# Performance work log

Measured on AMD Instinct MI355X. Metric: run time of the kernel, lower is better.

## Reference

```python
import jax, jax.numpy as jnp
from jax import lax
import numpy as np

D_MODEL = 1024
BATCH = 2
SEQ = 8192
DEPTH = 2

LRU_WIDTH = D_MODEL
LRU_BLOCKS = 16
LRU_BW = LRU_WIDTH // LRU_BLOCKS
CONV_W = 4
LRU_C = 8.0
DIL_PATTERNS = ((128, 1), (512, 4), (2048, 16))
N_GROUPS = 3
HEADS_PER_GROUP = 8
HEAD_DIM = 64
ATT_WIDTH = N_GROUPS * HEADS_PER_GROUP * HEAD_DIM
ATT_OUT = HEADS_PER_GROUP * HEAD_DIM
BAND_BLK = 128
ROPE_THETA = 10000.0
GLA_HEADS = 4
GLA_DK = D_MODEL // 2 // GLA_HEADS
GLA_DV = D_MODEL // GLA_HEADS
GLA_KW = GLA_HEADS * GLA_DK
GLA_VW = GLA_HEADS * GLA_DV
GLA_RANK = 16
GLA_NORMALIZER = 16.0
GLA_CHUNK = 64
N_BRANCH = 3
EPS = 1e-6
IN_SIZES = (LRU_WIDTH, LRU_WIDTH, ATT_WIDTH, ATT_WIDTH, ATT_WIDTH, ATT_OUT,
            GLA_KW, GLA_KW, GLA_VW, GLA_VW, N_BRANCH * D_MODEL)
N_IN = sum(IN_SIZES)


def rmsnorm(x, g):
    xf = x.astype(jnp.float32)
    y = xf * lax.rsqrt(jnp.mean(xf * xf, axis=-1, keepdims=True) + EPS)
    return (y * g.astype(jnp.float32)).astype(x.dtype)


def rope(x, pos):
    half = x.shape[-1] // 2
    inv = ROPE_THETA ** (-(jnp.arange(half, dtype=jnp.float32) / half))
    ang = pos.astype(jnp.float32)[:, :, None] * inv
    ang = ang.reshape(ang.shape[:2] + (1,) * (x.ndim - 3) + (half,))
    cos, sin = jnp.cos(ang), jnp.sin(ang)
    xf = x.astype(jnp.float32)
    x1, x2 = xf[..., :half], xf[..., half:]
    return jnp.concatenate([x1 * cos - x2 * sin, x2 * cos + x1 * sin], axis=-1).astype(x.dtype)


def causal_dwconv(x, w, b):
    K = w.shape[0]
    S = x.shape[1]
    xp = jnp.pad(x, ((0, 0), (K - 1, 0), (0, 0)))
    y = b + xp[:, 0:S] * w[0]
    for k in range(1, K):
        y = y + xp[:, k:k + S] * w[k]
    return y


def rg_lru(x, w_a, b_a, w_x, b_x, lam):
    B, S, W = x.shape
    xf = x.astype(jnp.float32)
    xb = xf.reshape(B, S, LRU_BLOCKS, LRU_BW)
    r = jax.nn.sigmoid(jnp.einsum('bsnj,njk->bsnk', xb, w_a.astype(jnp.float32)).reshape(B, S, W) + b_a)
    i = jax.nn.sigmoid(jnp.einsum('bsnj,njk->bsnk', xb, w_x.astype(jnp.float32)).reshape(B, S, W) + b_x)
    log_a = -LRU_C * r * jax.nn.softplus(-lam.astype(jnp.float32))
    a = jnp.exp(log_a)
    u = jnp.sqrt(-jnp.expm1(2.0 * log_a)) * (i * xf)

    def combine(e1, e2):
        a1, b1 = e1
        a2, b2 = e2
        return a1 * a2, a2 * b1 + b2

    _, h = lax.associative_scan(combine, (a, u), axis=1)
    return h.astype(x.dtype)


def dilated_group(q, k, v, window, dil):
    B, S, H, dh = q.shape
    span = window // dil
    unit = dil * BAND_BLK
    pad = (-S) % unit
    L = (S + pad) // dil
    nb = L // BAND_BLK

    def to_blocks(t):
        t = jnp.pad(t, ((0, 0), (0, pad), (0, 0), (0, 0)))
        t = t.reshape(B, L, dil, H, dh).transpose(0, 2, 1, 3, 4)
        return t.reshape(B, dil, nb, BAND_BLK, H, dh)

    def band_keys(t):
        prev = jnp.pad(t, ((0, 0), (0, 0), (1, 0), (0, 0), (0, 0), (0, 0)))[:, :, :-1]
        return jnp.concatenate([prev, t], axis=3)

    qb = to_blocks(q)
    kc = band_keys(to_blocks(k))
    vc = band_keys(to_blocks(v)).astype(jnp.float32)
    s = jnp.einsum('bdnqhe,bdnkhe->bdnhqk', qb, kc, preferred_element_type=jnp.float32)
    qi = jnp.arange(BAND_BLK)[:, None]
    kj = jnp.arange(2 * BAND_BLK)[None, :]
    rel = qi + BAND_BLK - kj
    band = (rel >= 0) & (rel <= span)
    has_prev = (jnp.arange(nb) > 0)[:, None, None] | (kj >= BAND_BLK)[None]
    mask = band[None] & has_prev
    s = jnp.where(mask[:, None], s, -jnp.inf)
    m = jnp.max(s, axis=-1, keepdims=True)
    p = jnp.exp(s - m)
    l = jnp.sum(p, axis=-1, keepdims=True)
    o = jnp.einsum('bdnhqk,bdnkhe->bdnqhe', p / l, vc)
    lse = jnp.swapaxes((m + jnp.log(l))[..., 0], 3, 4)
    o = o.reshape(B, dil, L, H, dh).transpose(0, 2, 1, 3, 4).reshape(B, L * dil, H, dh)[:, :S]
    lse = lse.reshape(B, dil, L, H).transpose(0, 2, 1, 3).reshape(B, L * dil, H)[:, :S]
    return o, lse


def gla_chunked(q, k, v, log_alpha):
    B, S, H, dk = q.shape
    dv = v.shape[-1]
    C = GLA_CHUNK
    n = S // C
    f32 = jnp.float32
    q = q.astype(f32).reshape(B, n, C, H, dk) * (dk ** -0.5)
    k = k.astype(f32).reshape(B, n, C, H, dk)
    v = v.astype(f32).reshape(B, n, C, H, dv)
    b = jnp.cumsum(log_alpha.astype(f32).reshape(B, n, C, H, dk), axis=2)
    b_last = b[:, :, -1:]
    q_dec = q * jnp.exp(b)
    k_inv = k * jnp.exp(-b)
    k_end = k * jnp.exp(b_last - b)
    causal = jnp.tril(jnp.ones((C, C), dtype=bool))
    att = jnp.where(causal, jnp.einsum('bnqhk,bnshk->bnhqs', q_dec, k_inv), 0.0)
    o = jnp.einsum('bnhqs,bnshv->bnqhv', att, v)
    kv = jnp.einsum('bnshk,bnshv->nbhkv', k_end, v)
    decay = jnp.moveaxis(jnp.exp(b_last[:, :, 0]), 1, 0)

    def step(state, inp):
        dec, kv_c = inp
        return dec[..., None] * state + kv_c, state

    _, prev = lax.scan(step, jnp.zeros((B, H, dk, dv), f32), (decay, kv))
    o = o + jnp.einsum('bnqhk,nbhkv->bnqhv', q_dec, prev)
    return o.reshape(B, S, H, dv)


def hybrid_layer(x, c_act, pos, ada_w, ada_b, norm_g, w_in, conv_w, conv_b,
                 lru_wa, lru_ba, lru_wx, lru_bx, lru_lambda, qn_g, kn_g,
                 gla_a1, gla_a2, gla_ab, gla_on_g, proj_a, proj_b, proj_c, w_o):
    B, S, D = x.shape
    mod = c_act @ ada_w + ada_b
    shift, scale, gate = jnp.split(mod, 3, axis=-1)
    h = rmsnorm(x, norm_g) * (1.0 + scale[:, None]) + shift[:, None]
    z = h @ w_in
    (a_x, a_g, b_q, b_k, b_v, b_g, c_q, c_k, c_v, c_g, m_g) = jnp.split(
        z, np.cumsum(IN_SIZES)[:-1].tolist(), axis=-1)

    ya = rg_lru(causal_dwconv(a_x, conv_w, conv_b), lru_wa, lru_ba, lru_wx, lru_bx, lru_lambda)
    ya = ya * jax.nn.silu(a_g)

    shp = (B, S, N_GROUPS, HEADS_PER_GROUP, HEAD_DIM)
    q = rope(rmsnorm(b_q.reshape(shp), qn_g[:, None, :]), pos) * (HEAD_DIM ** -0.5)
    k = rope(rmsnorm(b_k.reshape(shp), kn_g[:, None, :]), pos)
    v = b_v.reshape(shp)
    outs, lses = [], []
    for g, (win, dil) in enumerate(DIL_PATTERNS):
        o_g, lse_g = dilated_group(q[:, :, g], k[:, :, g], v[:, :, g], win, dil)
        outs.append(o_g)
        lses.append(lse_g)
    wts = jax.nn.softmax(jnp.stack(lses, axis=0), axis=0)
    yb = jnp.sum(wts[..., None] * jnp.stack(outs, axis=0), axis=0)
    yb = yb.reshape(B, S, ATT_OUT).astype(x.dtype) * jax.nn.silu(b_g)

    log_alpha = jax.nn.log_sigmoid(((h @ gla_a1) @ gla_a2 + gla_ab).astype(jnp.float32)) / GLA_NORMALIZER
    yc = gla_chunked(c_q.reshape(B, S, GLA_HEADS, GLA_DK), c_k.reshape(B, S, GLA_HEADS, GLA_DK),
                     c_v.reshape(B, S, GLA_HEADS, GLA_DV), log_alpha.reshape(B, S, GLA_HEADS, GLA_DK))
    yc = rmsnorm(yc, gla_on_g).reshape(B, S, GLA_VW).astype(x.dtype) * jax.nn.silu(c_g)

    mg = jax.nn.sigmoid(m_g).reshape(B, S, N_BRANCH, D)
    merged = mg[:, :, 0] * (ya @ proj_a) + mg[:, :, 1] * (yb @ proj_b) + mg[:, :, 2] * (yc @ proj_c)
    return x + gate[:, None] * (merged @ w_o)


def setup_inputs(seed: int = 0) -> dict:
    key = jax.random.key(seed)
    ks = jax.random.split(key, 24)
    D = D_MODEL
    nrm = lambda k, shp, s: jax.random.normal(k, shp, jnp.float32) * s
    x = nrm(ks[0], (BATCH, SEQ, D), 1.0)
    c = nrm(ks[1], (BATCH, D), 1.0)
    positions = (jnp.arange(SEQ, dtype=jnp.int32)[None, :]
                 + jax.random.randint(ks[2], (BATCH, 1), 0, 4096, dtype=jnp.int32))
    ada_w = nrm(ks[3], (DEPTH, D, 3 * D), 0.2 * D ** -0.5)
    ada_b = jnp.concatenate([nrm(ks[4], (DEPTH, 2 * D), 0.02),
                             1.0 + nrm(ks[5], (DEPTH, D), 0.02)], axis=-1)
    norm_g = 1.0 + nrm(ks[6], (DEPTH, D), 0.02)
    w_in = nrm(ks[7], (DEPTH, D, N_IN), D ** -0.5)
    conv_w = nrm(ks[8], (DEPTH, CONV_W, LRU_WIDTH), CONV_W ** -0.5)
    conv_b = nrm(ks[9], (DEPTH, LRU_WIDTH), 0.02)
    lru_wa = nrm(ks[10], (DEPTH, LRU_BLOCKS, LRU_BW, LRU_BW), LRU_BW ** -0.5)
    lru_ba = nrm(ks[11], (DEPTH, LRU_WIDTH), 0.02)
    lru_wx = nrm(ks[12], (DEPTH, LRU_BLOCKS, LRU_BW, LRU_BW), LRU_BW ** -0.5)
    lru_bx = nrm(ks[13], (DEPTH, LRU_WIDTH), 0.02)
    u = jax.random.uniform(ks[14], (DEPTH, LRU_WIDTH), jnp.float32, 0.9, 0.999)
    a0 = u ** (1.0 / LRU_C)
    lru_lambda = jnp.log(a0) - jnp.log1p(-a0)
    qn_g = 1.0 + nrm(ks[15], (DEPTH, N_GROUPS, HEAD_DIM), 0.02)
    kn_g = 1.0 + nrm(ks[16], (DEPTH, N_GROUPS, HEAD_DIM), 0.02)
    gla_a1 = nrm(ks[17], (DEPTH, D, GLA_RANK), D ** -0.5)
    gla_a2 = nrm(ks[18], (DEPTH, GLA_RANK, GLA_KW), GLA_RANK ** -0.5)
    gla_ab = nrm(ks[19], (DEPTH, GLA_KW), 0.02)
    gla_on_g = 1.0 + nrm(ks[20], (DEPTH, GLA_DV), 0.02)
    proj_a = nrm(ks[21], (DEPTH, LRU_WIDTH, D), LRU_WIDTH ** -0.5)
    proj_b = nrm(ks[22], (DEPTH, ATT_OUT, D), ATT_OUT ** -0.5)
    kk = jax.random.split(ks[23], 2)
    proj_c = nrm(kk[0], (DEPTH, GLA_VW, D), GLA_VW ** -0.5)
    w_o = nrm(kk[1], (DEPTH, D, D), D ** -0.5)
    return {'x': x, 'c': c, 'positions': positions, 'ada_w': ada_w, 'ada_b': ada_b,
            'norm_g': norm_g, 'w_in': w_in, 'conv_w': conv_w, 'conv_b': conv_b,
            'lru_wa': lru_wa, 'lru_ba': lru_ba, 'lru_wx': lru_wx, 'lru_bx': lru_bx,
            'lru_lambda': lru_lambda, 'qn_g': qn_g, 'kn_g': kn_g, 'gla_a1': gla_a1,
            'gla_a2': gla_a2, 'gla_ab': gla_ab, 'gla_on_g': gla_on_g, 'proj_a': proj_a,
            'proj_b': proj_b, 'proj_c': proj_c, 'w_o': w_o}


def reference(x, c, positions, ada_w, ada_b, norm_g, w_in, conv_w, conv_b,
              lru_wa, lru_ba, lru_wx, lru_bx, lru_lambda, qn_g, kn_g,
              gla_a1, gla_a2, gla_ab, gla_on_g, proj_a, proj_b, proj_c, w_o):
    c_act = jax.nn.silu(c)
    for l in range(DEPTH):
        x = hybrid_layer(x, c_act, positions, ada_w[l], ada_b[l], norm_g[l], w_in[l],
                         conv_w[l], conv_b[l], lru_wa[l], lru_ba[l], lru_wx[l], lru_bx[l],
                         lru_lambda[l], qn_g[l], kn_g[l], gla_a1[l], gla_a2[l], gla_ab[l],
                         gla_on_g[l], proj_a[l], proj_b[l], proj_c[l], w_o[l])
    return x
```

## Files before the change

### kernel.hip

```cpp
#include <hip/hip_runtime.h>
#include <cstdio>
#include <cstdint>

#ifndef MK_SPLIT
#define MK_SPLIT 0
#endif
#ifndef REP
#define REP 0
#endif

#define LAS __attribute__((address_space(3)))
#define GAS __attribute__((address_space(1)))
#define DI __device__ __forceinline__
typedef _Float16 h16x2 __attribute__((ext_vector_type(2)));
typedef unsigned short bf16_t;
typedef short bf16x8 __attribute__((ext_vector_type(8)));
typedef short s16x4 __attribute__((ext_vector_type(4)));
typedef float f32x4 __attribute__((ext_vector_type(4)));
typedef float f32x2 __attribute__((ext_vector_type(2)));
typedef float f32x16 __attribute__((ext_vector_type(16)));
typedef unsigned u32x4 __attribute__((ext_vector_type(4)));
typedef unsigned u32x2 __attribute__((ext_vector_type(2)));
typedef __bf16 bf16x2_t __attribute__((ext_vector_type(2)));

// ... 28 lines not shown
    return v;
}
DI bf16x8 pack_step(const f32x16& x, int s) {
    u32x4 p;
    p[0] = pk2(x[8 * s + 0], x[8 * s + 1]); p[1] = pk2(x[8 * s + 2], x[8 * s + 3]);
    p[2] = pk2(x[8 * s + 4], x[8 * s + 5]); p[3] = pk2(x[8 * s + 6], x[8 * s + 7]);
    return __builtin_bit_cast(bf16x8, p);
}

namespace pg8 {
#define PG8_LAS __attribute__((address_space(3)))
constexpr int BM = 256, BK = 64, HALF = 128, HTB = HALF * BK * 2, STAGE_BYTES = 8 * HTB, NXCD = 8, WGM = 8;
__host__ __device__ __forceinline__ int lds_byte(int r, int c) { const int st = (r >> 4) * 2 + (c >> 5), rr = r & 15, cc = c & 31, ob = rr * 64 + cc * 2; return st * 1024 + (ob ^ (((ob >> 9) & 1) << 5)); }
__host__ __device__ __forceinline__ void stage_rc(int b, int& R, int& C) { const int st = b / 1024, sb = b % 1024, swz = sb ^ (((sb >> 9) & 1) << 5); R = (st >> 1) * 16 + swz / 64; C = (st & 1) * 32 + (swz % 64) / 2; }
__host__ __device__ __forceinline__ int perm32(int rho) { const int n = rho >> 4, i = rho & 15; return 8 * (i >> 2) + 4 * n + (i & 3); }
struct Unit { int pm, pn; };
struct StaticOrder {
    int nM, nN, nwg, G, c;
    __host__ __device__ void init(int M, int N, int G_, int c_) { nM = M / BM; nN = N / BM; nwg = nM * nN; G = G_; c = c_; }
    __host__ __device__ bool next(int i, Unit& u) const {
        const long L = (long)i * G + c; if (L >= nwg) return false;
        int wgid = (int)L; { const int q = nwg / NXCD, r = nwg % NXCD, xcd = wgid % NXCD, off = wgid / NXCD; wgid = (xcd < r ? xcd * (q + 1) : r * (q + 1) + (xcd - r) * q) + off; }
        const int nig = WGM * nN, gid = wgid / nig, fm = gid * WGM, gsz = (nM - fm) < WGM ? (nM - fm) : WGM;
        u.pm = fm + ((wgid % nig) % gsz); u.pn = (wgid % nig) / gsz; return true;
    }
};
struct APlain { const bf16_t* A; int lda;
    DI const char* at(int pm, int t) const { return (const char*)(A + (size_t)pm * 256 * lda + (size_t)t * 64); } };
struct ASeg3 { const bf16_t* A0; const bf16_t* A1; const bf16_t* A2; int lda;
    DI const char* at(int pm, int t) const { const bf16_t* base = t < 16 ? A0 + t * 64 : (t < 24 ? A1 + (t - 16) * 64 : A2 + (t - 24) * 64); return (const char*)(base + (size_t)pm * 256 * lda); } };

template <class Epi, class AP, class Sched>
__device__ __forceinline__ void gemm_phase(PG8_LAS unsigned char* lds, int tid, const AP ap, const bf16_t* Bt, int ldb, int K, const Sched& S, const Epi& E) {
    const int wid = __builtin_amdgcn_readfirstlane(tid >> 6), lane = tid & 63, wr = wid >> 2, wc = wid & 3, fr = lane & 15, fq = lane >> 4;
    const int nt = K / BK, lda = ap.lda;
    unsigned voffA[2], voffB[2];
#pragma unroll
    for (int i = 0; i < 2; ++i) { int R, C; stage_rc(tid * 16 + i * 8192, R, C); const int Rb = Epi::PERM ? ((R & ~31) + perm32(R & 31)) : R;
        voffA[i] = (unsigned)(R * lda + C) * 2u; voffB[i] = (unsigned)(Rb * ldb + C) * 2u; }
    const size_t kstep = (size_t)(BK * 2);
    const size_t hstepA = (size_t)HALF * lda * 2, hstepB = (size_t)HALF * ldb * 2;
    const size_t tstepB = 2 * hstepB;
    const unsigned ldsw = (unsigned)wid * 1024u;
    const int aoff = lds_byte(wr * 64 + fr, fq * 8), boff = lds_byte(wc * 32 + fr, fq * 8);
#define PG8_SA(b, h) (((b) * 2 + (h)) * HTB)
#define PG8_SB(b, h) ((4 + (b) * 2 + (h)) * HTB)
#define PG8_STAGE(bufoff, gbase, voff) do { _Pragma("unroll") for (int _i = 0; _i < 2; ++_i) \
        __builtin_amdgcn_global_load_lds((const unsigned*)((const char*)(gbase) + (voff)[_i]), (PG8_LAS unsigned*)(lds + (bufoff) + ldsw + _i * 8192), 16, 0, 0); } while (0)
#define PG8_LDA(dst, b, h) do { _Pragma("unroll") for (int m = 0; m < 4; ++m) _Pragma("unroll") for (int k = 0; k < 2; ++k) dst[m][k] = *(const PG8_LAS bf16x8*)(lds + PG8_SA(b, h) + aoff + m * 2048 + k * 1024); } while (0)
#define PG8_LDB(dst, b, h) do { _Pragma("unroll") for (int n = 0; n < 2; ++n) _Pragma("unroll") for (int k = 0; k < 2; ++k) dst[n][k] = *(const PG8_LAS bf16x8*)(lds + PG8_SB(b, h) + boff + n * 2048 + k * 1024); } while (0)
#define PG8_MMA(ai, bj, At, Bt_) do { __builtin_amdgcn_s_setprio(1); _Pragma("unroll") for (int m = 0; m < 4; ++m) _Pragma("unroll") for (int n = 0; n < 2; ++n) _Pragma("unroll") for (int k = 0; k < 2; ++k) \
        acc[ai][bj][m][n] = __builtin_amdgcn_mfma_f32_16x16x32_bf16(Bt_[n][k], At[m][k], acc[ai][bj][m][n], 0, 0, 0); __builtin_amdgcn_s_setprio(0); } while (0)
#define PG8_WAIT_V(n) asm volatile("s_waitcnt vmcnt(" #n ")" ::: "memory")
#define PG8_WAIT_L(n) asm volatile("s_waitcnt lgkmcnt(" #n ")" ::: "memory")
#define PG8_BAR __builtin_amdgcn_s_barrier()
#define PG8_SCHED __builtin_amdgcn_sched_barrier(0)
    Unit cur, nxt; int ui = 0;
    if (!S.next(0, cur)) return;
    f32x4 acc[2][2][4][2];
#pragma unroll
    for (int a = 0; a < 2; ++a)
#pragma unroll
        for (int b = 0; b < 2; ++b)
#pragma unroll
            for (int m = 0; m < 4; ++m)
#pragma unroll
                for (int n = 0; n < 2; ++n) acc[a][b][m][n] = (f32x4){0.f, 0.f, 0.f, 0.f};
    bf16x8 At[4][2], B0[2][2], B1[2][2];
    const char* cB = (const char*)Bt + (size_t)cur.pn * tstepB;
    {
        const char* cA0 = ap.at(cur.pm, 0); const char* cA1 = ap.at(cur.pm, 1);
        PG8_STAGE(PG8_SB(0, 0), cB, voffB); PG8_STAGE(PG8_SB(0, 1), cB + hstepB, voffB); PG8_STAGE(PG8_SA(0, 0), cA0, voffA); PG8_STAGE(PG8_SA(0, 1), cA0 + hstepA, voffA);
        if (wr == 1) PG8_BAR;
        PG8_WAIT_V(2); PG8_BAR;
        PG8_STAGE(PG8_SB(1, 0), cB + kstep, voffB); PG8_STAGE(PG8_SA(1, 0), cA1, voffA); PG8_STAGE(PG8_SB(1, 1), cB + hstepB + kstep, voffB);
        PG8_WAIT_V(6); PG8_BAR;
    }
    for (;;) {
        const bool has_next = S.next(ui + 1, nxt);
        const Unit nu = has_next ? nxt : cur;
        const char* nB = (const char*)Bt + (size_t)nu.pn * tstepB;
        for (int t = 0; t < nt; t += 2) {
            const bool last = (t == nt - 2);
            asm volatile("" : "+v"(voffA[0]), "+v"(voffA[1]), "+v"(voffB[0]), "+v"(voffB[1]));
            if constexpr (Epi::KHOOK) { E.khook(acc, cur, t, wr, wc, fr, fq); PG8_SCHED; }
            const char* a1 = ap.at(cur.pm, t + 1);
            const char* a2 = last ? ap.at(nu.pm, 0) : ap.at(cur.pm, t + 2);
            const char* a3 = last ? ap.at(nu.pm, 1) : ap.at(cur.pm, t + 3);
            const char* b2 = last ? nB : cB + (size_t)(t + 2) * kstep;
            const char* b3 = b2 + kstep;
            PG8_LDB(B0, 0, 0); PG8_LDB(B1, 0, 1); PG8_SCHED; PG8_LDA(At, 0, 0); PG8_STAGE(PG8_SA(1, 1), a1 + hstepA, voffA);
            PG8_WAIT_V(8); PG8_WAIT_L(0); PG8_BAR; PG8_MMA(0, 0, At, B0); PG8_MMA(0, 1, At, B1); PG8_BAR; PG8_SCHED;
            PG8_LDA(At, 0, 1); PG8_STAGE(PG8_SB(0, 0), b2, voffB); PG8_STAGE(PG8_SB(0, 1), b2 + hstepB, voffB); PG8_STAGE(PG8_SA(0, 0), a2, voffA);
            PG8_WAIT_V(8); PG8_WAIT_L(0); PG8_BAR; PG8_MMA(1, 0, At, B0); PG8_MMA(1, 1, At, B1); PG8_BAR; PG8_SCHED;
            PG8_LDB(B0, 1, 0); PG8_LDB(B1, 1, 1); PG8_SCHED; PG8_LDA(At, 1, 0); PG8_STAGE(PG8_SA(0, 1), a2 + hstepA, voffA);
            PG8_WAIT_V(8); PG8_WAIT_L(0); PG8_BAR; PG8_MMA(0, 0, At, B0); PG8_MMA(0, 1, At, B1); PG8_BAR; PG8_SCHED;
            PG8_LDA(At, 1, 1); PG8_STAGE(PG8_SB(1, 0), b3, voffB); PG8_STAGE(PG8_SB(1, 1), b3 + hstepB, voffB); PG8_STAGE(PG8_SA(1, 0), a3, voffA);
            PG8_WAIT_V(8); PG8_WAIT_L(0); PG8_BAR; PG8_MMA(1, 0, At, B0); PG8_MMA(1, 1, At, B1); PG8_BAR; PG8_SCHED;
        }
        if (wr == 0) PG8_BAR;
        E(acc, cur, wr, wc, fr, fq);
        if (!has_next) break;
#pragma unroll
        for (int a = 0; a < 2; ++a)
#pragma unroll
            for (int b = 0; b < 2; ++b)
#pragma unroll
                for (int m = 0; m < 4; ++m)
#pragma unroll
                    for (int n = 0; n < 2; ++n) acc[a][b][m][n] = (f32x4){0.f, 0.f, 0.f, 0.f};
        cur = nxt; cB = nB; ++ui;
        if (wr == 1) PG8_BAR;
    }
    PG8_WAIT_V(0);
    PG8_BAR;
#undef PG8_SA
#undef PG8_SB
#undef PG8_STAGE
#undef PG8_LDA
#undef PG8_LDB
#undef PG8_MMA
#undef PG8_WAIT_V
#undef PG8_WAIT_L
#undef PG8_BAR
#undef PG8_SCHED
}
}

constexpr size_t MiB = 1u << 20;
constexpr size_t WS_CTL = 0, CTL_ZERO_BYTES = 64 * 1024;
constexpr size_t WS_MODF = 1 * MiB;
constexpr size_t WS_MODP = WS_MODF + 64 * 1024;
constexpr size_t WS_LRUW = 2 * MiB;
constexpr size_t WS_GDEC = WS_LRUW + 256 * 1024;
constexpr size_t WS_LR   = 3 * MiB;
constexpr size_t WS_ROPE = 4 * MiB;
constexpr size_t WS_LSE  = 8 * MiB;
constexpr size_t WS_LA   = 10 * MiB;
constexpr size_t WS_LH   = 11 * MiB;
constexpr size_t WS_LC   = 12 * MiB;
constexpr size_t WS_WO   = 13 * MiB;
constexpr size_t WS_WP   = 15 * MiB;
constexpr size_t WS_WIN  = 20 * MiB;
constexpr size_t WS_H    = 46 * MiB;
constexpr size_t WS_AX   = 78 * MiB;
constexpr size_t WS_Q    = 110 * MiB;
constexpr size_t WS_K    = 158 * MiB;
constexpr size_t WS_VT   = 206 * MiB;
constexpr size_t WS_CQ   = 254 * MiB;
constexpr size_t WS_CK   = 270 * MiB;
constexpr size_t WS_CV   = 286 * MiB;
constexpr size_t WS_YA   = 318 * MiB;
constexpr size_t WS_KV   = 350 * MiB;
constexpr size_t WS_END  = 414 * MiB;
constexpr size_t WS_MG = WS_Q, WS_YB = WS_VT, WS_MERGED = WS_AX, WS_YC = WS_CV;
constexpr size_t WS_BG = WS_KV + 32 * MiB;
constexpr size_t WS_ACUM = WS_KV + 48 * MiB;

constexpr int RING_BYTES = 131072, LDSCTL_OFF = RING_BYTES, MISC_OFF = LDSCTL_OFF + 320, LDS_BYTES = 147456;
constexpr int NWAVES = 8, NTHR = 512;

typedef GAS unsigned gu32;
#define RLX_AGENT __ATOMIC_RELAXED, __HIP_MEMORY_SCOPE_AGENT
#define XB_TMO      128
#define XB_XCNT(j)  (256  + 64 * (j))
#define XB_XSUB(j)  (1280 + 64 * (j))
#define XB_XGEN(j)  (2304 + 64 * (j))
#define XB_TOP      3328
#define XB_TOPGEN   3392
#define XCD_BAR_WORDS 3456
#define XB_SPIN_CAP (1u << 18)
DI unsigned xb_ld(unsigned* p)              { return __hip_atomic_load(p, __ATOMIC_RELAXED, __HIP_MEMORY_SCOPE_AGENT); }
DI unsigned xb_add(unsigned* p, unsigned v) { return __hip_atomic_fetch_add(p, v, __ATOMIC_RELAXED, __HIP_MEMORY_SCOPE_AGENT); }
DI unsigned xb_xcc_id() { return (unsigned)__builtin_amdgcn_s_getreg((3 << 11) | 20) & 0xFu; }
#define XB_SPIN(cond, bar) do { unsigned _sp = 0; while (cond) { __builtin_amdgcn_s_sleep(1); \
// ... 9 lines not shown
    unsigned sum, cnt, mine, sp = 0u;
    for (;;) {
        sum = 0u; cnt = 0u; mine = 0u;
#pragma unroll
        for (unsigned j = 0; j < 16; ++j) { const unsigned c = xb_ld(&bar[XB_XCNT(j)]); sum += c; cnt += (c > 0u) ? 1u : 0u; mine = (j == x) ? c : mine; }
        if (sum == G) break;
        __builtin_amdgcn_s_sleep(1);
        if ((++sp & 255u) == 0u) { if (xb_ld(&bar[XB_TMO])) break; if (sp > XB_SPIN_CAP) { atomicAdd(&bar[XB_TMO], 1u); break; } }
    }
    nloc = mine > 0u ? mine : 1u; nx = cnt > 0u ? cnt : 1u;
}
DI void xcd_barrier(const XcdBarrier& b, int tid) {
    asm volatile("s_waitcnt vmcnt(0)" ::: "memory");
    __syncthreads();
    if (tid == 0) {
        unsigned* bar = b.bar;
        __builtin_amdgcn_s_waitcnt(0);
        unsigned nloc = b.st[0], nx = b.st[1];
        if (nloc == 0u) { xcd_barrier_complete(bar, b.x, nloc, nx); b.st[0] = nloc; b.st[1] = nx; }
        const unsigned old = xb_add(&bar[XB_XSUB(b.x)], 1u);
        const unsigned gen = old / nloc;
        if (old + 1u == (gen + 1u) * nloc) {
            __builtin_amdgcn_fence(__ATOMIC_RELEASE, "agent");
            asm volatile("s_waitcnt vmcnt(0)" ::: "memory");
            const unsigned og = xb_add(&bar[XB_TOP], 1u);
            const unsigned tg = og / nx;
            if (og + 1u == (tg + 1u) * nx) xb_add(&bar[XB_TOPGEN], 1u);
            else XB_SPIN(xb_ld(&bar[XB_TOPGEN]) == tg, bar);
            __builtin_amdgcn_fence(__ATOMIC_ACQUIRE, "agent");
            xb_add(&bar[XB_XGEN(b.x)], 1u);
            asm volatile("s_waitcnt vmcnt(0)" ::: "memory");
        } else {
            XB_SPIN(xb_ld(&bar[XB_XGEN(b.x)]) == gen, bar);
            __builtin_amdgcn_fence(__ATOMIC_ACQUIRE, "agent");
            asm volatile("s_waitcnt vmcnt(0)" ::: "memory");
        }
    }
    __syncthreads();
}

struct Args { const float* in[24]; float* out; unsigned char* ws; int ph_lo, ph_hi; };
#define ARGIN(A, i) ([&]() -> const float* { int _i = (i); asm volatile("" : "+s"(_i)); return (const float*)(const GAS float*)(A).in[_i]; }())
#define ARGOUT(A) ((float*)(GAS float*)(A).out)
struct Frame {
    LAS unsigned char* lds;
    int wave, vcu, G;
    GAS unsigned char* ws;
};
DI int lane_id() { int l; asm volatile("v_mbcnt_lo_u32_b32 %0, -1, 0\n\tv_mbcnt_hi_u32_b32 %0, -1, %0" : "=v"(l)); return l; }
#define FRAME_LT const int lane = lane_id(); const int tid = F.wave * 64 + lane; (void)tid; (void)lane

DI void phase_pre(const Frame& F, const Args& a) {
    FRAME_LT;
#ifndef LAYOUT_PAD
#define LAYOUT_PAD 2
#endif
    if (LAYOUT_PAD & 1) asm volatile("s_nop 0"); if (LAYOUT_PAD & 2) asm volatile("s_nop 0\n\ts_nop 0"); if (LAYOUT_PAD & 4) asm volatile("s_nop 0\n\ts_nop 0\n\ts_nop 0\n\ts_nop 0");
    const int* pos = (const int*)ARGIN(a, 2);
    h16x2* rope = (h16x2*)(F.ws + WS_ROPE);
    const int gt = F.vcu * NTHR + tid, GT = F.G * NTHR;
    for (int i = gt; i < T * 32; i += GT) {
        const int m = i >> 5, fi = i & 31;
        const float angf = (float)pos[m] * c_invf[fi];
        const double ang = (double)angf;
        const double kq = __builtin_rint(ang * 0.63661977236758134308);
        const double y = (ang - kq * 1.5707963267948966192) - kq * 6.123233995736766e-17;
        const double y2 = y * y;
        double sn = y * (1.0 + y2 * (-1.0 / 6 + y2 * (1.0 / 120 + y2 * (-1.0 / 5040 + y2 * (1.0 / 362880 + y2 * (-1.0 / 39916800 + y2 * (1.0 / 6227020800.0)))))));
        double cs = 1.0 + y2 * (-0.5 + y2 * (1.0 / 24 + y2 * (-1.0 / 720 + y2 * (1.0 / 40320 + y2 * (-1.0 / 3628800 + y2 * (1.0 / 479001600.0))))));
        const int q = ((int)kq) & 3;
        double c, s;
        if (q == 0) { c = cs; s = sn; } else if (q == 1) { c = -sn; s = cs; } else if (q == 2) { c = -cs; s = -sn; } else { c = sn; s = -cs; }
        rope[i] = (h16x2){(_Float16)(float)c, (_Float16)(float)s};
    }
    const float* cvec = ARGIN(a, 1); const float* ada_w = ARGIN(a, 3);
    float* modp = (float*)(F.ws + WS_MODP);
    for (int i = gt; i < 16 * 2 * 3072; i += GT) {
        const int j = i % 3072, l = (i / 3072) & 1, sl = i / 6144;
        float a0 = 0.f, a1 = 0.f;
        const float* w = ada_w + ((size_t)l * DM + sl * 64) * 3072 + j;
#pragma unroll 8
        for (int c = 0; c < 64; ++c) { const float wv = w[(size_t)c * 3072]; a0 += siluf_(cvec[sl * 64 + c]) * wv; a1 += siluf_(cvec[DM + sl * 64 + c]) * wv; }
        modp[((sl * 2 + l) * 2 + 0) * 3072 + j] = a0; modp[((sl * 2 + l) * 2 + 1) * 3072 + j] = a1;
    }
}

DI void convert_item(const float* Wcol, int ldw, bf16_t* drow, float scale = 1.0f) {
    float v[32];
#pragma unroll
    for (int kk = 0; kk < 32; ++kk) v[kk] = Wcol[(size_t)kk * ldw] * scale;
#pragma unroll
    for (int j = 0; j < 4; ++j) { u32x4 o; o.x = pk2(v[8 * j], v[8 * j + 1]); o.y = pk2(v[8 * j + 2], v[8 * j + 3]); o.z = pk2(v[8 * j + 4], v[8 * j + 5]); o.w = pk2(v[8 * j + 6], v[8 * j + 7]);
        *(u32x4*)(drow + 8 * j) = o; }
}
DI int win_dst_row(int n) {
    if (n < 1024) return n;
    if (n < 2048) return 8192 + (n - 1024);
    if (n < 5120) {
        const int isk = n >= 3584; const int x = n - (isk ? 3584 : 2048);
        const int tl = x >> 8, L = x & 255, wc = L >> 6, bj = (L >> 5) & 1, r = L & 31;
        return (isk ? 2560 : 1024) + tl * 256 + 128 * bj + 32 * wc + r;
    }
    if (n < 6656) return 4096 + (n - 5120);
    if (n < 7168) return 7680 + (n - 6656);
    if (n < 7680) return 5632 + (n - 7168);
    if (n < 8192) return 6144 + (n - 7680);
    if (n < 9216) return 6656 + (n - 8192);
    if (n < 10240) return 9216 + (n - 9216);
    return n;
}
// ... 51 lines not shown
        bf16_t* H = (bf16_t*)(F.ws + WS_H); float* LR = (float*)(F.ws + WS_LR);
        const int gw = F.vcu * NWAVES + F.wave, NGW = F.G * NWAVES;
        f32x4 gv[4];
#pragma unroll
        for (int j = 0; j < 4; ++j) gv[j] = *(const f32x4*)(ng + 4 * lane + 256 * j);
        f32x4 nv[4];
        if (gw < T) { const f32x4* xr = (const f32x4*)(xin + (size_t)gw * DM) + lane;
#pragma unroll
            for (int j = 0; j < 4; ++j) nv[j] = xr[64 * j]; }
        for (int m = gw; m < T; m += NGW) {
            const int b = m >> 13;
            f32x4 v[4]; float ss = 0.f;
#pragma unroll
            for (int j = 0; j < 4; ++j) { v[j] = nv[j]; ss += (v[j].x * v[j].x + v[j].y * v[j].y) + (v[j].z * v[j].z + v[j].w * v[j].w); }
            if (m + NGW < T) { const f32x4* xr = (const f32x4*)(xin + (size_t)(m + NGW) * DM) + lane;
#pragma unroll
                for (int j = 0; j < 4; ++j) nv[j] = xr[64 * j]; }
            const float rinv = 1.0f / sqrtf(wave_sum(ss, lane) * (1.f / DM) + EPS);
            float lr[16];
#pragma unroll
            for (int r = 0; r < 16; ++r) lr[r] = 0.f;
            unsigned long long* o8 = (unsigned long long*)(H + (size_t)m * DM) + lane;
#pragma unroll
            for (int j = 0; j < 4; ++j) {
                const int c0 = 4 * lane + 256 * j;
                const f32x4 scv = *(const LAS f32x4*)(sc + b * 1024 + c0), shv = *(const LAS f32x4*)(sh + b * 1024 + c0);
                f32x4 hv;
#pragma unroll
                for (int e = 0; e < 4; ++e) hv[e] = v[j][e] * rinv * gv[j][e] * (1.0f + scv[e]) + shv[e];
                o8[64 * j] = (unsigned long long)pk2(hv.x, hv.y) | ((unsigned long long)pk2(hv.z, hv.w) << 32);
#pragma unroll
                for (int r = 0; r < 16; ++r) { const f32x4 av = *(const LAS f32x4*)(a1T + r * 1024 + c0); lr[r] += (hv.x * av.x + hv.y * av.y) + (hv.z * av.z + hv.w * av.w);
                    if ((r & 3) == 3) asm volatile("" ::: "memory"); }
            }
            float a8[8], a4[4], a2[2], a1v;
            { const bool up = (lane & 32) != 0;
#pragma unroll
              for (int r = 0; r < 8; ++r) { const float keep = up ? lr[r + 8] : lr[r], send = up ? lr[r] : lr[r + 8]; a8[r] = keep + shx(send, lane, 32); } }
            { const bool up = (lane & 16) != 0;
#pragma unroll
              for (int r = 0; r < 4; ++r) { const float keep = up ? a8[r + 4] : a8[r], send = up ? a8[r] : a8[r + 4]; a4[r] = keep + shx(send, lane, 16); } }
            { const bool up = (lane & 8) != 0;
#pragma unroll
              for (int r = 0; r < 2; ++r) { const float keep = up ? a4[r + 2] : a4[r], send = up ? a4[r] : a4[r + 2]; a2[r] = keep + shx(send, lane, 8); } }
            { const bool up = (lane & 4) != 0; const float keep = up ? a2[1] : a2[0], send = up ? a2[0] : a2[1]; a1v = keep + shx(send, lane, 4); }
            a1v += shx(a1v, lane, 2); a1v += shx(a1v, lane, 1);
            if ((lane & 3) == 0) LR[(size_t)m * 16 + (lane >> 2)] = a1v;
        }
    }
}

template <int mode> struct EpiG1 {
    static constexpr bool PERM = true, KHOOK = false;
    bool dry;
    GAS unsigned char* ws; const float* qn_g; const float* kn_g;
    DI void store_plain(const f32x4 (&acc)[2][2][4][2], bf16_t* base, int ldc, int col0, int row0, float sc) const {
#pragma unroll
        for (int ai = 0; ai < 2; ++ai)
#pragma unroll
            for (int m = 0; m < 4; ++m) { bf16_t* rowp = base + (size_t)(row0 + ai * 128 + m * 16) * ldc + col0;
#pragma unroll
                for (int bj = 0; bj < 2; ++bj) { const f32x4 v0 = acc[ai][bj][m][0] * sc, v1 = acc[ai][bj][m][1] * sc;
                    u32x4 w; w.x = pk2(v0[0], v0[1]); w.y = pk2(v0[2], v0[3]); w.z = pk2(v1[0], v1[1]); w.w = pk2(v1[2], v1[3]);
                    *(u32x4*)(rowp + bj * 128) = w; } }
    }
    DI void operator()(f32x4 (&acc)[2][2][4][2], const pg8::Unit& u, int wr, int wc, int, int) const {
        const int ln_ = lane_id(), fr = ln_ & 15, fq = ln_ >> 4;
        const int pn = u.pn, row0 = u.pm * 256 + wr * 64 + fr, cw = wc * 32 + 8 * fq;
        if (mode == 0) {
            if (pn < 4) { store_plain(acc, (bf16_t*)(ws + WS_AX), 1024, pn * 256 + cw, row0, 1.0f); }
            else if (pn < 16) {
                const bool isk = pn >= 10; const int t6 = pn - (isk ? 10 : 4), g = t6 >> 1;
                bf16_t* base = (bf16_t*)(ws + (isk ? WS_K : WS_Q));
                const float* gn = (isk ? kn_g : qn_g) + g * 64;
                const float sc = isk ? 1.0f : 0.125f * LOG2E;
                const u32x4* rope = (const u32x4*)(ws + WS_ROPE);
                u32x4 rp[2][4][2];
#pragma unroll
                for (int m = 0; m < 4; ++m) { const u32x4* p = rope + (size_t)(row0 + m * 16) * 8 + 2 * fq; rp[0][m][0] = p[0]; rp[0][m][1] = p[1]; }
                f32x4 g0[2], g1[2];
#pragma unroll
                for (int n = 0; n < 2; ++n) { g0[n] = *(const f32x4*)(gn + 8 * fq + 4 * n); g1[n] = *(const f32x4*)(gn + 32 + 8 * fq + 4 * n); }
#pragma unroll
                for (int ai = 0; ai < 2; ++ai)
#pragma unroll
                    for (int m = 0; m < 4; ++m) {
                        const int row = row0 + ai * 128 + m * 16;
                        if (ai == 0) { const u32x4* p = rope + (size_t)(row + 128) * 8 + 2 * fq; rp[1][m][0] = p[0]; rp[1][m][1] = p[1]; }
                        float ss = 0.f;
#pragma unroll
                        for (int bj = 0; bj < 2; ++bj)
#pragma unroll
                            for (int n = 0; n < 2; ++n) { const f32x4 x = acc[ai][bj][m][n]; ss += (x[0] * x[0] + x[1] * x[1]) + (x[2] * x[2] + x[3] * x[3]); }
                        ss += shx(ss, fq * 16 + fr, 16); ss += shx(ss, fq * 16 + fr, 32);
                        const float rinv = __builtin_amdgcn_rsqf(ss * (1.f / 64.f) + EPS) * sc;
                        u32x4 w1, w2;
#pragma unroll
                        for (int n = 0; n < 2; ++n) {
                            const u32x4 cw4 = rp[ai][m][n];
                            const f32x4 y1 = acc[ai][0][m][n] * rinv * g0[n], y2 = acc[ai][1][m][n] * rinv * g1[n];
                            float a[4], b[4];
#pragma unroll
                            for (int e = 0; e < 4; ++e) { const unsigned wv = cw4[e]; const h16x2 cs = __builtin_bit_cast(h16x2, wv);   const float c = (float)cs[0], sn = (float)cs[1];
                                a[e] = y1[e] * c - y2[e] * sn; b[e] = y2[e] * c + y1[e] * sn; }
                            w1[2 * n] = pk2(a[0], a[1]); w1[2 * n + 1] = pk2(a[2], a[3]); w2[2 * n] = pk2(b[0], b[1]); w2[2 * n + 1] = pk2(b[2], b[3]);
                        }
// ... 22 lines not shown
                bf16_t* Y; int col0;
                if (pn < 4) { Y = (bf16_t*)(ws + WS_YA); col0 = pn * 256; } else { Y = (bf16_t*)(ws + WS_YC); col0 = (pn - 4) * 256; }
                const bool isa = pn < 4;
#pragma unroll
                for (int ai = 0; ai < 2; ++ai)
#pragma unroll
                    for (int bj = 0; bj < 2; ++bj)
#pragma unroll
                        for (int m = 0; m < 4; ++m)
#pragma unroll
                            for (int n = 0; n < 2; ++n) asm volatile("" : "+v"(acc[ai][bj][m][n]));
                const unsigned char* AC = (const unsigned char*)(ws + WS_ACUM);
                const float* LC = (const float*)(ws + WS_LC);
                u32x4 yv[8][2]; u32x2 av[8][2]; f32x4 lc[2][2][2];
                auto ld_item = [&](int i) { const size_t ro = (size_t)(row0 + (i >> 2) * 128 + (i & 3) * 16) * 1024 + col0 + cw;
#pragma unroll
                    for (int bj = 0; bj < 2; ++bj) { yv[i][bj] = *(const u32x4*)(Y + ro + bj * 128); av[i][bj] = isa ? *(const u32x2*)(AC + ro + bj * 128) : (u32x2){0u, 0u}; } };
                auto ld_lc = [&](int ai) {
#pragma unroll
                    for (int bj = 0; bj < 2; ++bj)
#pragma unroll
                        for (int n = 0; n < 2; ++n) lc[ai][bj][n] = isa ? *(const f32x4*)(LC + (size_t)(u.pm * 4 + ai * 2 + wr) * 1024 + col0 + cw + bj * 128 + 4 * n) * (1.0f / 255.0f) : (f32x4){0.f, 0.f, 0.f, 0.f}; };
                ld_lc(0); ld_item(0); ld_item(1);
#pragma unroll
                for (int i = 0; i < 8; ++i) { const int ai = i >> 2, m = i & 3; const size_t ro = (size_t)(row0 + ai * 128 + m * 16) * 1024 + col0 + cw;
                    if (i + 2 < 8) ld_item(i + 2);
                    if (i == 2) ld_lc(1);
#pragma unroll
                    for (int bj = 0; bj < 2; ++bj) { const u32x4 y = yv[i][bj]; const u32x2 q = av[i][bj]; const f32x4 v0 = acc[ai][bj][m][0], v1 = acc[ai][bj][m][1], c0 = lc[ai][bj][0], c1 = lc[ai][bj][1];
                        u32x4 w;
                        w.x = pk2((bflo(y.x) + (float)(q.x & 255u) * c0[0]) * siluf_(v0[0]), (bfhi(y.x) + (float)((q.x >> 8) & 255u) * c0[1]) * siluf_(v0[1]));
                        w.y = pk2((bflo(y.y) + (float)((q.x >> 16) & 255u) * c0[2]) * siluf_(v0[2]), (bfhi(y.y) + (float)(q.x >> 24) * c0[3]) * siluf_(v0[3]));
                        w.z = pk2((bflo(y.z) + (float)(q.y & 255u) * c1[0]) * siluf_(v1[0]), (bfhi(y.z) + (float)((q.y >> 8) & 255u) * c1[1]) * siluf_(v1[1]));
                        w.w = pk2((bflo(y.w) + (float)((q.y >> 16) & 255u) * c1[2]) * siluf_(v1[2]), (bfhi(y.w) + (float)(q.y >> 24) * c1[3]) * siluf_(v1[3]));
                        if (!dry) *(u32x4*)(Y + ro + bj * 128) = w; }
                    asm volatile("" ::: "memory"); }
            } else {
                bf16_t* MG = (bf16_t*)(ws + WS_MG); const int col0 = (pn - 8) * 256 + cw;
#pragma unroll
                for (int ai = 0; ai < 2; ++ai)
#pragma unroll
                    for (int m = 0; m < 4; ++m) { bf16_t* rowp = MG + (size_t)(row0 + ai * 128 + m * 16) * 3072 + col0;
#pragma unroll
                        for (int bj = 0; bj < 2; ++bj) { const f32x4 v0 = acc[ai][bj][m][0], v1 = acc[ai][bj][m][1];
                            u32x4 w; w.x = pk2(sigmoidf_(v0[0]), sigmoidf_(v0[1])); w.y = pk2(sigmoidf_(v0[2]), sigmoidf_(v0[3])); w.z = pk2(sigmoidf_(v1[0]), sigmoidf_(v1[1])); w.w = pk2(sigmoidf_(v1[2]), sigmoidf_(v1[3]));
                            *(u32x4*)(rowp + bj * 128) = w; } }
            }
        }
    }
};

struct EpiG2 {
    static constexpr bool PERM = true, KHOOK = true;
    GAS unsigned char* ws;
    DI void scale(f32x4 (&acc)[2][2][4][2], const pg8::Unit& u, int wr, int wc, int, int, int brn, int brd) const {
        const int ln_ = lane_id(), fr = ln_ & 15, fq = ln_ >> 4;
        const bf16_t* MG = (const bf16_t*)(ws + WS_MG);
        const int row0 = u.pm * 256 + wr * 64 + fr, col0 = u.pn * 256 + wc * 32 + 8 * fq;
#pragma unroll
        for (int ai = 0; ai < 2; ++ai) {
            u32x4 nu[4][2], de[4][2];
#pragma unroll
            for (int m = 0; m < 4; ++m) { const bf16_t* rowp = MG + (size_t)(row0 + ai * 128 + m * 16) * 3072 + col0;
#pragma unroll
                for (int bj = 0; bj < 2; ++bj) { nu[m][bj] = *(const u32x4*)(rowp + brn * 1024 + bj * 128); if (brd >= 0) de[m][bj] = *(const u32x4*)(rowp + brd * 1024 + bj * 128); } }
#pragma unroll
            for (int m = 0; m < 4; ++m)
#pragma unroll
                for (int bj = 0; bj < 2; ++bj) {
                    const u32x4 n4 = nu[m][bj];
                    float r[8] = {bflo(n4.x), bfhi(n4.x), bflo(n4.y), bfhi(n4.y), bflo(n4.z), bfhi(n4.z), bflo(n4.w), bfhi(n4.w)};
                    if (brd >= 0) { const u32x4 d4 = de[m][bj];
                        const float d[8] = {bflo(d4.x), bfhi(d4.x), bflo(d4.y), bfhi(d4.y), bflo(d4.z), bfhi(d4.z), bflo(d4.w), bfhi(d4.w)};
#pragma unroll
                        for (int e = 0; e < 8; ++e) r[e] = r[e] * __builtin_amdgcn_rcpf(d[e]); }
#pragma unroll
                    for (int e = 0; e < 4; ++e) { acc[ai][bj][m][0][e] *= r[e]; acc[ai][bj][m][1][e] *= r[4 + e]; }
                }
            asm volatile("" ::: "memory");
        }
    }
    DI void khook(f32x4 (&acc)[2][2][4][2], const pg8::Unit& u, int t, int wr, int wc, int fr, int fq) const {
        if (t == 16 || t == 24) { const int brn = (t == 16) ? 0 : 1; scale(acc, u, wr, wc, fr, fq, brn, brn + 1); }
    }
    DI void operator()(f32x4 (&acc)[2][2][4][2], const pg8::Unit& u, int wr, int wc, int, int) const {
        scale(acc, u, wr, wc, 0, 0, 2, -1);
        const int ln_ = lane_id(), fr = ln_ & 15, fq = ln_ >> 4;
        bf16_t* O = (bf16_t*)(ws + WS_MERGED);
        const int row0 = u.pm * 256 + wr * 64 + fr, col0 = u.pn * 256 + wc * 32 + 8 * fq;
#pragma unroll
        for (int ai = 0; ai < 2; ++ai)
#pragma unroll
            for (int m = 0; m < 4; ++m) { bf16_t* rowp = O + (size_t)(row0 + ai * 128 + m * 16) * 1024 + col0;
#pragma unroll
                for (int bj = 0; bj < 2; ++bj) { const f32x4 v0 = acc[ai][bj][m][0], v1 = acc[ai][bj][m][1];
                    u32x4 w; w.x = pk2(v0[0], v0[1]); w.y = pk2(v0[2], v0[3]); w.z = pk2(v1[0], v1[1]); w.w = pk2(v1[2], v1[3]);
                    *(u32x4*)(rowp + bj * 128) = w; } }
    }
};

struct EpiNull {
    static constexpr bool PERM = true, KHOOK = false;
    DI void operator()(f32x4 (&acc)[2][2][4][2], const pg8::Unit&, int, int, int, int) const {
#pragma unroll
        for (int ai = 0; ai < 2; ++ai)
#pragma unroll
            for (int bj = 0; bj < 2; ++bj)
#pragma unroll
                for (int m = 0; m < 4; ++m)
#pragma unroll
                    for (int n = 0; n < 2; ++n) asm volatile("" :: "v"(acc[ai][bj][m][n]));
    }
};
struct EpiG3 {
    static constexpr bool PERM = false, KHOOK = false;
    const float* xin; float* out; const float* gate;
    DI void operator()(f32x4 (&acc)[2][2][4][2], const pg8::Unit& u, int wr, int wc, int, int) const {
        const int ln_ = lane_id(), fr = ln_ & 15, fq = ln_ >> 4;
        const int row0 = u.pm * 256 + wr * 64 + fr, col0 = u.pn * 256 + wc * 32 + 4 * fq, b = (u.pm * 256) >> 13;
        f32x4 gv[2][2];
#pragma unroll
        for (int bj = 0; bj < 2; ++bj)
#pragma unroll
            for (int n = 0; n < 2; ++n) gv[bj][n] = *(const f32x4*)(gate + b * 3072 + col0 + bj * 128 + n * 16);
#pragma unroll
        for (int ai = 0; ai < 2; ++ai)
#pragma unroll
            for (int m = 0; m < 4; ++m) { const size_t off = (size_t)(row0 + ai * 128 + m * 16) * 1024 + col0;
#pragma unroll
                for (int bj = 0; bj < 2; ++bj)
#pragma unroll
                    for (int n = 0; n < 2; ++n) { const f32x4 xv = *(const f32x4*)(xin + off + bj * 128 + n * 16);
                        *(f32x4*)(out + off + bj * 128 + n * 16) = xv + gv[bj][n] * acc[ai][bj][m][n]; } }
    }
};

DI u32x4 widen_pair(u32x2 ev, u32x2 od) {
    const auto rx = __builtin_amdgcn_permlane32_swap(ev.x, od.x, false, false);
    const auto ry = __builtin_amdgcn_permlane32_swap(ev.y, od.y, false, false);
    u32x4 w; w.x = rx[0]; w.y = ry[0]; w.z = rx[1]; w.w = ry[1]; return w;
}
typedef short v4i16_t __attribute__((ext_vector_type(4)));
DI s16x4 tr_read(const LAS void* p) { return __builtin_bit_cast(s16x4, __builtin_amdgcn_ds_read_tr16_b64_v4i16((LAS v4i16_t*)p)); }
constexpr int AT_PITCH = 144, AT_VP = 192, AT_K = 0, AT_V = 384 * AT_PITCH;
struct AttPre { u32x4 k[6], v[6]; bf16x8 qf[4]; };
DI void att_decode(int ub, int& g, int& b, int& hh, int& dsh, int& r, int& m0) {
    const int x8 = ub & 31; hh = (ub >> 5) & 7; b = (ub >> 8) & 1; g = ub >> 9;
    dsh = 2 * g; r = x8 >> (5 - dsh); const int cb = x8 & ((32 >> dsh) - 1); m0 = 256 * cb;
}
DI void att_issue(AttPre& p, int ub, const Frame& F, int lane) {
    const int tid = F.wave * 64 + lane;
    const bf16_t* Qb = (const bf16_t*)(F.ws + WS_Q); const bf16_t* Kb = (const bf16_t*)(F.ws + WS_K); const bf16_t* Vb = (const bf16_t*)(F.ws + WS_VT);
    int g, b, hh, dsh, r, m0; att_decode(ub, g, b, hh, dsh, r, m0);
    const int colb = g * 512 + hh * 64;
#pragma unroll
    for (int i = 0; i < 6; ++i) {
        const int c = tid + NTHR * i, j = c >> 3, ch = c & 7, ci = m0 - 128 + j;
        if (ci >= 0) { const size_t off = ((size_t)b * 8192 + ((size_t)ci << dsh) + r) * 1536 + colb + 8 * ch; p.k[i] = *(const u32x4*)(Kb + off); p.v[i] = *(const u32x4*)(Vb + off); }
    }
    const int ql = lane & 31, h = lane >> 5;
    const size_t tokq = (size_t)b * 8192 + ((size_t)(m0 + 32 * F.wave + ql) << dsh) + r;
    const bf16_t* qp = Qb + tokq * 1536 + colb + 8 * h;
#pragma unroll
    for (int kk = 0; kk < 4; ++kk) p.qf[kk] = *(const bf16x8*)(qp + 16 * kk);
}
DI void att_computeA(const AttPre& p, int ub, const Frame& F, int lane) {
    const int tid = F.wave * 64 + lane;
    int g, b, hh, dsh, r, m0; att_decode(ub, g, b, hh, dsh, r, m0);
// ... 618 lines not shown
```

Before: 1.749 ms.

## Restructure GEMM prologue and K-loop peeling to relax vmcnt waits across tiles

The GEMM prologue now issues all eight stage loads before a single full wait, replacing the staggered partial waits. The K-loop is peeled into first, middle and last trips. The first trip waits with a per-epilogue vmcnt allowance (VMOPS), so outstanding epilogue stores from the previous tile do not stall it. The stage of A(1,1) for the next tile moves to the end of the last trip, accumulator zeroing is pinned with asm barriers, and the layout padding nops become a single nop. These are meant to cut pipeline bubbles at tile boundaries, at the risk of miscounting outstanding memory ops (correctness) and larger code.

```diff
diff --git a/kernel.hip b/kernel.hip
--- a/kernel.hip
+++ b/kernel.hip
@@ -104,6 +104,7 @@
 #define PG8_MMA(ai, bj, At, Bt_) do { __builtin_amdgcn_s_setprio(1); _Pragma("unroll") for (int m = 0; m < 4; ++m) _Pragma("unroll") for (int n = 0; n < 2; ++n) _Pragma("unroll") for (int k = 0; k < 2; ++k) \
         acc[ai][bj][m][n] = __builtin_amdgcn_mfma_f32_16x16x32_bf16(Bt_[n][k], At[m][k], acc[ai][bj][m][n], 0, 0, 0); __builtin_amdgcn_s_setprio(0); } while (0)
 #define PG8_WAIT_V(n) asm volatile("s_waitcnt vmcnt(" #n ")" ::: "memory")
+#define PG8_WAIT_VN(n) asm volatile("s_waitcnt vmcnt(%0)" :: "n"(n) : "memory")
 #define PG8_WAIT_L(n) asm volatile("s_waitcnt lgkmcnt(" #n ")" ::: "memory")
 #define PG8_BAR __builtin_amdgcn_s_barrier()
 #define PG8_SCHED __builtin_amdgcn_sched_barrier(0)
@@ -117,39 +118,41 @@
 #pragma unroll
             for (int m = 0; m < 4; ++m)
 #pragma unroll
-                for (int n = 0; n < 2; ++n) acc[a][b][m][n] = (f32x4){0.f, 0.f, 0.f, 0.f};
+                for (int n = 0; n < 2; ++n) { acc[a][b][m][n] = (f32x4){0.f, 0.f, 0.f, 0.f}; asm volatile("" : "+v"(acc[a][b][m][n])); }
     bf16x8 At[4][2], B0[2][2], B1[2][2];
     const char* cB = (const char*)Bt + (size_t)cur.pn * tstepB;
     {
         const char* cA0 = ap.at(cur.pm, 0); const char* cA1 = ap.at(cur.pm, 1);
         PG8_STAGE(PG8_SB(0, 0), cB, voffB); PG8_STAGE(PG8_SB(0, 1), cB + hstepB, voffB); PG8_STAGE(PG8_SA(0, 0), cA0, voffA); PG8_STAGE(PG8_SA(0, 1), cA0 + hstepA, voffA);
+        PG8_STAGE(PG8_SB(1, 0), cB + kstep, voffB); PG8_STAGE(PG8_SA(1, 0), cA1, voffA); PG8_STAGE(PG8_SB(1, 1), cB + hstepB + kstep, voffB); PG8_STAGE(PG8_SA(1, 1), cA1 + hstepA, voffA);
         if (wr == 1) PG8_BAR;
-        PG8_WAIT_V(2); PG8_BAR;
-        PG8_STAGE(PG8_SB(1, 0), cB + kstep, voffB); PG8_STAGE(PG8_SA(1, 0), cA1, voffA); PG8_STAGE(PG8_SB(1, 1), cB + hstepB + kstep, voffB);
-        PG8_WAIT_V(6); PG8_BAR;
+        PG8_WAIT_V(0); PG8_BAR; PG8_BAR;
     }
     for (;;) {
         const bool has_next = S.next(ui + 1, nxt);
         const Unit nu = has_next ? nxt : cur;
         const char* nB = (const char*)Bt + (size_t)nu.pn * tstepB;
-        for (int t = 0; t < nt; t += 2) {
-            const bool last = (t == nt - 2);
-            asm volatile("" : "+v"(voffA[0]), "+v"(voffA[1]), "+v"(voffB[0]), "+v"(voffB[1]));
-            if constexpr (Epi::KHOOK) { E.khook(acc, cur, t, wr, wc, fr, fq); PG8_SCHED; }
-            const char* a1 = ap.at(cur.pm, t + 1);
-            const char* a2 = last ? ap.at(nu.pm, 0) : ap.at(cur.pm, t + 2);
-            const char* a3 = last ? ap.at(nu.pm, 1) : ap.at(cur.pm, t + 3);
-            const char* b2 = last ? nB : cB + (size_t)(t + 2) * kstep;
-            const char* b3 = b2 + kstep;
-            PG8_LDB(B0, 0, 0); PG8_LDB(B1, 0, 1); PG8_SCHED; PG8_LDA(At, 0, 0); PG8_STAGE(PG8_SA(1, 1), a1 + hstepA, voffA);
-            PG8_WAIT_V(8); PG8_WAIT_L(0); PG8_BAR; PG8_MMA(0, 0, At, B0); PG8_MMA(0, 1, At, B1); PG8_BAR; PG8_SCHED;
-            PG8_LDA(At, 0, 1); PG8_STAGE(PG8_SB(0, 0), b2, voffB); PG8_STAGE(PG8_SB(0, 1), b2 + hstepB, voffB); PG8_STAGE(PG8_SA(0, 0), a2, voffA);
-            PG8_WAIT_V(8); PG8_WAIT_L(0); PG8_BAR; PG8_MMA(1, 0, At, B0); PG8_MMA(1, 1, At, B1); PG8_BAR; PG8_SCHED;
-            PG8_LDB(B0, 1, 0); PG8_LDB(B1, 1, 1); PG8_SCHED; PG8_LDA(At, 1, 0); PG8_STAGE(PG8_SA(0, 1), a2 + hstepA, voffA);
-            PG8_WAIT_V(8); PG8_WAIT_L(0); PG8_BAR; PG8_MMA(0, 0, At, B0); PG8_MMA(0, 1, At, B1); PG8_BAR; PG8_SCHED;
-            PG8_LDA(At, 1, 1); PG8_STAGE(PG8_SB(1, 0), b3, voffB); PG8_STAGE(PG8_SB(1, 1), b3 + hstepB, voffB); PG8_STAGE(PG8_SA(1, 0), a3, voffA);
-            PG8_WAIT_V(8); PG8_WAIT_L(0); PG8_BAR; PG8_MMA(1, 0, At, B0); PG8_MMA(1, 1, At, B1); PG8_BAR; PG8_SCHED;
-        }
+#define PG8_TRIP(WAITF, ST11) do { \
+            asm volatile("" : "+v"(voffA[0]), "+v"(voffA[1]), "+v"(voffB[0]), "+v"(voffB[1]));     \
+            if constexpr (Epi::KHOOK) { E.khook(acc, cur, t, wr, wc, fr, fq); PG8_SCHED; } \
+            const char* a1 = ap.at(cur.pm, t + 1); \
+            const char* a2 = last ? ap.at(nu.pm, 0) : ap.at(cur.pm, t + 2); \
+            const char* a3 = last ? ap.at(nu.pm, 1) : ap.at(cur.pm, t + 3); \
+            const char* b2 = last ? nB : cB + (size_t)(t + 2) * kstep; \
+            const char* b3 = b2 + kstep; \
+            PG8_LDB(B0, 0, 0); PG8_LDB(B1, 0, 1); PG8_SCHED; PG8_LDA(At, 0, 0); if (ST11) PG8_STAGE(PG8_SA(1, 1), a1 + hstepA, voffA); \
+            WAITF; PG8_WAIT_L(0); PG8_BAR; PG8_MMA(0, 0, At, B0); PG8_MMA(0, 1, At, B1); PG8_BAR; PG8_SCHED; \
+            PG8_LDA(At, 0, 1); PG8_STAGE(PG8_SB(0, 0), b2, voffB); PG8_STAGE(PG8_SB(0, 1), b2 + hstepB, voffB); PG8_STAGE(PG8_SA(0, 0), a2, voffA); \
+            WAITF; PG8_WAIT_L(0); PG8_BAR; PG8_MMA(1, 0, At, B0); PG8_MMA(1, 1, At, B1); PG8_BAR; PG8_SCHED; \
+            PG8_LDB(B0, 1, 0); PG8_LDB(B1, 1, 1); PG8_SCHED; PG8_LDA(At, 1, 0); PG8_STAGE(PG8_SA(0, 1), a2 + hstepA, voffA); \
+            WAITF; PG8_WAIT_L(0); PG8_BAR; PG8_MMA(0, 0, At, B0); PG8_MMA(0, 1, At, B1); PG8_BAR; PG8_SCHED; \
+            PG8_LDA(At, 1, 1); PG8_STAGE(PG8_SB(1, 0), b3, voffB); PG8_STAGE(PG8_SB(1, 1), b3 + hstepB, voffB); PG8_STAGE(PG8_SA(1, 0), a3, voffA); \
+            PG8_WAIT_V(8); PG8_WAIT_L(0); PG8_BAR; PG8_MMA(1, 0, At, B0); PG8_MMA(1, 1, At, B1); PG8_BAR; PG8_SCHED; } while (0)
+        { const int t = 0; constexpr bool last = false; PG8_TRIP(PG8_WAIT_VN(8 + Epi::VMOPS), false); }
+        for (int t = 2; t < nt - 2; t += 2) { constexpr bool last = false; PG8_TRIP(PG8_WAIT_V(8), true); }
+        { const int t = nt - 2; constexpr bool last = true; PG8_TRIP(PG8_WAIT_V(8), true);
+          PG8_STAGE(PG8_SA(1, 1), ap.at(nu.pm, 1) + hstepA, voffA); PG8_SCHED; }
+#undef PG8_TRIP
         if (wr == 0) PG8_BAR;
         E(acc, cur, wr, wc, fr, fq);
         if (!has_next) break;
@@ -160,7 +163,7 @@
 #pragma unroll
                 for (int m = 0; m < 4; ++m)
 #pragma unroll
-                    for (int n = 0; n < 2; ++n) acc[a][b][m][n] = (f32x4){0.f, 0.f, 0.f, 0.f};
+                    for (int n = 0; n < 2; ++n) { acc[a][b][m][n] = (f32x4){0.f, 0.f, 0.f, 0.f}; asm volatile("" : "+v"(acc[a][b][m][n])); }
         cur = nxt; cB = nB; ++ui;
         if (wr == 1) PG8_BAR;
     }
@@ -173,6 +176,7 @@
 #undef PG8_LDB
 #undef PG8_MMA
 #undef PG8_WAIT_V
+#undef PG8_WAIT_VN
 #undef PG8_WAIT_L
 #undef PG8_BAR
 #undef PG8_SCHED
@@ -288,10 +292,7 @@
 
 DI void phase_pre(const Frame& F, const Args& a) {
     FRAME_LT;
-#ifndef LAYOUT_PAD
-#define LAYOUT_PAD 2
-#endif
-    if (LAYOUT_PAD & 1) asm volatile("s_nop 0"); if (LAYOUT_PAD & 2) asm volatile("s_nop 0\n\ts_nop 0"); if (LAYOUT_PAD & 4) asm volatile("s_nop 0\n\ts_nop 0\n\ts_nop 0\n\ts_nop 0");
+    asm volatile("s_nop 0");
     const int* pos = (const int*)ARGIN(a, 2);
     h16x2* rope = (h16x2*)(F.ws + WS_ROPE);
     const int gt = F.vcu * NTHR + tid, GT = F.G * NTHR;
@@ -449,6 +450,7 @@
 
 template <int mode> struct EpiG1 {
     static constexpr bool PERM = true, KHOOK = false;
+    static constexpr int VMOPS = 16;
     bool dry;
     GAS unsigned char* ws; const float* qn_g; const float* kn_g;
     DI void store_plain(const f32x4 (&acc)[2][2][4][2], bf16_t* base, int ldc, int col0, int row0, float sc) const {
@@ -577,6 +579,7 @@
 
 struct EpiG2 {
     static constexpr bool PERM = true, KHOOK = true;
+    static constexpr int VMOPS = 0;
     GAS unsigned char* ws;
     DI void scale(f32x4 (&acc)[2][2][4][2], const pg8::Unit& u, int wr, int wc, int, int, int brn, int brd) const {
         const int ln_ = lane_id(), fr = ln_ & 15, fq = ln_ >> 4;
@@ -626,6 +629,7 @@
 
 struct EpiNull {
     static constexpr bool PERM = true, KHOOK = false;
+    static constexpr int VMOPS = 0;
     DI void operator()(f32x4 (&acc)[2][2][4][2], const pg8::Unit&, int, int, int, int) const {
 #pragma unroll
         for (int ai = 0; ai < 2; ++ai)
@@ -639,6 +643,7 @@
 };
 struct EpiG3 {
     static constexpr bool PERM = false, KHOOK = false;
+    static constexpr int VMOPS = 0;
     const float* xin; float* out; const float* gate;
     DI void operator()(f32x4 (&acc)[2][2][4][2], const pg8::Unit& u, int wr, int wc, int, int) const {
         const int ln_ = lane_id(), fr = ln_ & 15, fq = ln_ >> 4;
```

Result: no change. 1.746 ms (-0.2%).
